# Kernel optimization log

Hardware: AMD Instinct MI355X
Metric: run time of the kernel (lower is better)

Reference implementation:

```python
import math
import jax
import jax.numpy as jnp
from jax import lax

D_MODEL = 1024
BATCH = 8
SEQ = 4096
DEPTH = 2

MEM_LEN = 256
EPS = 1e-6
NEG_INF = -1e30
FORCE_SCORE = 1e4

POOL_WIDTH = D_MODEL // 2
POOL_WINDOWS = (2, 4, 8, 16)
POOL_GROUPS = len(POOL_WINDOWS)
POOL_GROUP_DIM = POOL_WIDTH // POOL_GROUPS
DN_WIDTH = D_MODEL - POOL_WIDTH
DN_HEAD_DIM = 128
DN_HEADS = DN_WIDTH // DN_HEAD_DIM
DN_CONV = 4
DN_CHUNK = 64
A_SIZES = (POOL_WIDTH, DN_WIDTH, DN_WIDTH, DN_WIDTH, DN_WIDTH, DN_HEADS, DN_HEADS)
IN_A_COLS = POOL_WIDTH + 4 * DN_WIDTH + 2 * DN_HEADS

NSA_HEAD_DIM = 64
NSA_HEADS = D_MODEL // NSA_HEAD_DIM
NSA_GROUPS = 4
NSA_REP = NSA_HEADS // NSA_GROUPS
NSA_KV = NSA_GROUPS * NSA_HEAD_DIM
CMP_LEN = 32
CMP_STRIDE = 16
CMP_HIDDEN = 2 * NSA_HEAD_DIM
SLC_LEN = 64
SLC_TOP = 16
WINDOW = 512
NSA_QBLOCK = 32
C_SIZES = (D_MODEL, NSA_KV, NSA_KV, NSA_KV, NSA_KV, NSA_KV, NSA_KV, 3 * NSA_HEADS)
IN_C_COLS = D_MODEL + 6 * NSA_KV + 3 * NSA_HEADS

XA_HEADS = 4
XA_HEAD_DIM = D_MODEL // XA_HEADS
FF_DIM = 4 * D_MODEL

N_EVEN = (DEPTH + 1) // 2
N_ODD = DEPTH // 2


def rmsnorm(x, g):
    xf = x.astype(jnp.float32)
    y = xf * lax.rsqrt(jnp.mean(xf * xf, axis=-1, keepdims=True) + EPS)
    return (y * g.astype(jnp.float32)).astype(x.dtype)


def l2norm(x):
    return x * lax.rsqrt(jnp.sum(x * x, axis=-1, keepdims=True) + EPS)


def alibi_slopes(n_heads):
    h = jnp.arange(1, n_heads + 1, dtype=jnp.float32)
    return jnp.exp2(-8.0 * h / n_heads)


def split_cols(z, sizes):
    outs, start = [], 0
    for n in sizes:
        outs.append(z[..., start:start + n])
        start += n
    return outs


def causal_depthwise_conv(x, w):
    width, ch = w.shape
    return lax.conv_general_dilated(
        x, w[:, None, :].astype(x.dtype), window_strides=(1,), padding=[(width - 1, 0)],
        dimension_numbers=('NWC', 'WIO', 'NWC'), feature_group_count=ch)


def multiscale_pool(u, pool_w, pool_scale):
    b, s, _ = u.shape
    uf = u.astype(jnp.float32)
    pos1 = jnp.arange(1, s + 1, dtype=jnp.float32)[None, :, None]
    outs = []
    for gi, win in enumerate(POOL_WINDOWS):
        ug = uf[..., gi * POOL_GROUP_DIM:(gi + 1) * POOL_GROUP_DIM]
        csum = jnp.pad(jnp.cumsum(ug, axis=1), ((0, 0), (1, 0), (0, 0)))
        lower = jnp.pad(csum, ((0, 0), (win - 1, 0), (0, 0)))[:, :s]
        mean = (csum[:, 1:] - lower) / jnp.minimum(pos1, float(win))
        outs.append(mean - ug)
    y = jnp.stack(outs, axis=2)
    y = jnp.einsum('bsgc,gcd->bsgd', y, pool_w.astype(jnp.float32)).reshape(b, s, POOL_WIDTH)
    return (y * pool_scale.astype(jnp.float32)).astype(u.dtype)


def gated_delta_rule(q, k, v, beta, log_decay):
    b, h, s, dk = q.shape
    dv = v.shape[-1]
    c = DN_CHUNK
    n = s // c
    q = q * (dk ** -0.5)
    q, k, v = (a.reshape(b, h, n, c, a.shape[-1]) for a in (q, k, v))
    beta = beta.reshape(b, h, n, c)
    gc = jnp.cumsum(log_decay.reshape(b, h, n, c), axis=-1)
    causal = jnp.tril(jnp.ones((c, c), dtype=bool))
    strict = jnp.tril(jnp.ones((c, c), dtype=bool), -1)
    diff = gc[..., :, None] - gc[..., None, :]
    decay_mat = jnp.where(causal, jnp.exp(jnp.where(causal, diff, 0.0)), 0.0)
    kb = k * beta[..., None]
    a_low = jnp.where(strict, jnp.einsum('bhnid,bhnjd->bhnij', kb, k) * decay_mat, 0.0)
    eye = jnp.eye(c, dtype=jnp.float32)
    t_mat = lax.linalg.triangular_solve(eye + a_low, jnp.broadcast_to(eye, a_low.shape),
                                        left_side=True, lower=True, unit_diagonal=True)
    w_c = jnp.matmul(t_mat, kb * jnp.exp(gc)[..., None])
    u_c = jnp.matmul(t_mat, v * beta[..., None])
    attn = jnp.where(causal, jnp.einsum('bhnid,bhnjd->bhnij', q, k) * decay_mat, 0.0)

    def step(state, xs):
        q_i, k_i, w_i, u_i, attn_i, gc_i = xs
        v_new = u_i - jnp.matmul(w_i, state)
        o_i = jnp.matmul(q_i * jnp.exp(gc_i)[..., None], state) + jnp.matmul(attn_i, v_new)
        g_last = gc_i[..., -1]
        k_dec = k_i * jnp.exp(g_last[..., None] - gc_i)[..., None]
        state = state * jnp.exp(g_last)[..., None, None] + jnp.einsum('bhcd,bhce->bhde', k_dec, v_new)
        return state, o_i

    xs = tuple(jnp.moveaxis(a, 2, 0) for a in (q, k, w_c, u_c, attn, gc))
    state0 = jnp.zeros((b, h, dk, dv), jnp.float32)
    _, o = lax.scan(step, state0, xs)
    return jnp.moveaxis(o, 0, 2).reshape(b, h, s, dv)


def gated_deltanet(q, k, v, gate, beta_logit, alpha_logit, conv_w, a_log, dt_bias, o_norm):
    b, s, _ = q.shape
    f32 = jnp.float32
    qkv = jax.nn.silu(causal_depthwise_conv(jnp.concatenate([q, k, v], axis=-1), conv_w))
    qkv = jnp.transpose(qkv.astype(f32).reshape(b, s, 3, DN_HEADS, DN_HEAD_DIM), (2, 0, 3, 1, 4))
    qh, kh, vh = l2norm(qkv[0]), l2norm(qkv[1]), qkv[2]
    beta = jnp.transpose(jax.nn.sigmoid(beta_logit.astype(f32)), (0, 2, 1))
    log_decay = -jnp.exp(a_log.astype(f32)) * jax.nn.softplus(alpha_logit.astype(f32) + dt_bias.astype(f32))
    o = gated_delta_rule(qh, kh, vh, beta, jnp.transpose(log_decay, (0, 2, 1)))
    o = jnp.transpose(o, (0, 2, 1, 3))
    o = rmsnorm(o, o_norm) * jax.nn.silu(gate.astype(f32).reshape(b, s, DN_HEADS, DN_HEAD_DIM))
    return o.reshape(b, s, DN_WIDTH).astype(q.dtype)


def pool_delta_mixer(h, w_in, pool_w, pool_scale, conv_w, a_log, dt_bias, o_norm, w_out):
    z = h @ w_in
    u, q, k, v, gate, beta_l, alpha_l = split_cols(z, A_SIZES)
    y_pool = multiscale_pool(u, pool_w, pool_scale)
    y_dn = gated_deltanet(q, k, v, gate, beta_l, alpha_l, conv_w, a_log, dt_bias, o_norm)
    return jnp.concatenate([y_pool, y_dn], axis=-1) @ w_out


def compress_kv(kv, pe, w1, w2):
    b, s, g, d = kv.shape
    n_str = s // CMP_STRIDE
    per = CMP_LEN // CMP_STRIDE
    n_cmp = n_str - per + 1
    c = kv.reshape(b, n_str, CMP_STRIDE, g, d)
    blocks = jnp.concatenate([c[:, j:j + n_cmp] for j in range(per)], axis=2)
    blocks = blocks + pe[None, None, :, None, :].astype(kv.dtype)
    flat = jnp.transpose(blocks, (0, 1, 3, 2, 4)).reshape(b, n_cmp, g, CMP_LEN * d)
    return jax.nn.silu(flat @ w1) @ w2


def nsa_attention(q, kc, vc, ks, vs, kw, vw, gate_logit, pe_k, w1_k, w2_k, pe_v, w1_v, w2_v):
    b, s, _ = q.shape
    dt = q.dtype
    f32 = jnp.float32
    g_, r_, d_ = NSA_GROUPS, NSA_REP, NSA_HEAD_DIM
    qh = q.reshape(b, s, g_, r_, d_)
    ck = compress_kv(kc.reshape(b, s, g_, d_), pe_k, w1_k, w2_k)
    cv = compress_kv(vc.reshape(b, s, g_, d_), pe_v, w1_v, w2_v)
    n_cmp = ck.shape[1]
    n_slc = s // SLC_LEN
    top_n = min(SLC_TOP, n_slc)
    ks_b = jnp.transpose(ks.reshape(b, n_slc, SLC_LEN, g_, d_), (0, 3, 1, 2, 4))
    vs_b = jnp.transpose(vs.reshape(b, n_slc, SLC_LEN, g_, d_), (0, 3, 1, 2, 4))
    kw_p = jnp.pad(kw.reshape(b, s, g_, d_), ((0, 0), (WINDOW, 0), (0, 0), (0, 0)))
    vw_p = jnp.pad(vw.reshape(b, s, g_, d_), ((0, 0), (WINDOW, 0), (0, 0), (0, 0)))
    gates = jax.nn.sigmoid(gate_logit.astype(f32)).reshape(b, s, g_, r_, 3)
    slopes = alibi_slopes(NSA_HEADS).reshape(g_, r_)
    scale = d_ ** -0.5
    c_lo = jnp.arange(n_cmp) * CMP_STRIDE
    cmp_end = c_lo + CMP_LEN - 1
    s_lo = jnp.arange(n_slc) * SLC_LEN
    overlap = jnp.clip(jnp.minimum(c_lo[:, None] + CMP_LEN, s_lo[None, :] + SLC_LEN)
                       - jnp.maximum(c_lo[:, None], s_lo[None, :]), 0, None).astype(f32) / CMP_LEN
    blk = jnp.arange(n_slc)
    in_blk = jnp.arange(SLC_LEN)
    win_off = jnp.arange(WINDOW + NSA_QBLOCK)
    b_idx = jnp.arange(b)[:, None, None, None]
    g_idx = jnp.arange(g_)[None, :, None, None]

    def one_block(i):
        q0 = i * NSA_QBLOCK
        qb = lax.dynamic_slice_in_dim(qh, q0, NSA_QBLOCK, axis=1)
        t = q0 + jnp.arange(NSA_QBLOCK)
        dist_c = (t[:, None] - cmp_end[None, :]).astype(f32)
        ok_c = dist_c >= 0
        sc = jnp.einsum('bqgrd,bcgd->bgrqc', qb, ck).astype(f32) * scale
        sc = jnp.where(ok_c, sc - slopes[:, :, None, None] * dist_c, NEG_INF)
        p_cmp = jnp.where(jnp.any(ok_c, axis=-1)[:, None], jax.nn.softmax(sc, axis=-1), 0.0)
        o_cmp = jnp.einsum('bgrqc,bcgd->bqgrd', p_cmp.astype(dt), cv)
        imp = jnp.einsum('bgrqc,cn->bgqn', p_cmp, overlap)
        cur = t[:, None] // SLC_LEN
        forced = (blk[None, :] == 0) | (blk[None, :] == cur) | (blk[None, :] == cur - 1)
        causal_blk = blk[None, :] * SLC_LEN <= t[:, None]
        imp = jnp.where(forced, FORCE_SCORE, jnp.where(causal_blk, imp, -1.0))
        _, idx = lax.top_k(imp, top_n)
        kg = ks_b[b_idx, g_idx, idx]
        vg = vs_b[b_idx, g_idx, idx]
        dist_s = (t[None, None, :, None, None] - (idx[..., None] * SLC_LEN + in_blk)).astype(f32)
        ss = jnp.einsum('bqgrd,bgqnld->bgrqnl', qb, kg).astype(f32) * scale
        ss = jnp.where(dist_s[:, :, None] >= 0,
                       ss - slopes[None, :, :, None, None, None] * dist_s[:, :, None], NEG_INF)
        p_slc = jax.nn.softmax(ss.reshape(b, g_, r_, NSA_QBLOCK, -1), axis=-1).reshape(ss.shape)
        o_slc = jnp.einsum('bgrqnl,bgqnld->bqgrd', p_slc.astype(dt), vg)
        kwb = lax.dynamic_slice_in_dim(kw_p, q0, WINDOW + NSA_QBLOCK, axis=1)
        vwb = lax.dynamic_slice_in_dim(vw_p, q0, WINDOW + NSA_QBLOCK, axis=1)
        kpos = q0 - WINDOW + win_off
        dist_w = t[:, None] - kpos[None, :]
        ok_w = (dist_w >= 0) & (dist_w < WINDOW) & (kpos[None, :] >= 0)
        sw = jnp.einsum('bqgrd,bkgd->bgrqk', qb, kwb).astype(f32) * scale
        sw = jnp.where(ok_w, sw - slopes[:, :, None, None] * dist_w.astype(f32), NEG_INF)
        p_win = jax.nn.softmax(sw, axis=-1)
        o_win = jnp.einsum('bgrqk,bkgd->bqgrd', p_win.astype(dt), vwb)
        gb = lax.dynamic_slice_in_dim(gates, q0, NSA_QBLOCK, axis=1)
        o = gb[..., 0:1] * o_cmp + gb[..., 1:2] * o_slc + gb[..., 2:3] * o_win
        return o.reshape(b, NSA_QBLOCK, NSA_HEADS * d_).astype(dt)

    out = lax.map(one_block, jnp.arange(s // NSA_QBLOCK))
    return jnp.moveaxis(out, 0, 1).reshape(b, s, NSA_HEADS * d_)
# ... rest of the reference not shown
```

## Files before the change

kernel.hip:

```cpp
#include <hip/hip_runtime.h>
#include <hip/hip_cooperative_groups.h>
#include <cstdio>
#include <cstdint>
namespace cg = cooperative_groups;
namespace pg8 {
#define PG8_LAS __attribute__((address_space(3)))
typedef unsigned short bf16_t;
typedef short bf16x8 __attribute__((ext_vector_type(8)));
typedef float f32x4 __attribute__((ext_vector_type(4)));
typedef unsigned u32x4 __attribute__((ext_vector_type(4)));
constexpr int BM = 256, BK = 64, HALF = 128, HTB = HALF * BK * 2  , STAGE_BYTES = 8 * HTB, NXCD = 8, WGM = 8;

__host__ __device__ __forceinline__ int lds_byte(int r, int c) { const int st = (r >> 4) * 2 + (c >> 5), rr = r & 15, cc = c & 31, ob = rr * 64 + cc * 2; return st * 1024 + (ob ^ (((ob >> 9) & 1) << 5)); }
__host__ __device__ __forceinline__ void stage_rc(int b, int& R, int& C) { const int st = b / 1024, sb = b % 1024, swz = sb ^ (((sb >> 9) & 1) << 5); R = (st >> 1) * 16 + swz / 64; C = (st & 1) * 32 + (swz % 64) / 2; }
__host__ __device__ __forceinline__ int perm32(int rho) { const int n = rho >> 4, i = rho & 15; return 8 * (i >> 2) + 4 * n + (i & 3); }

struct Unit { int pm, pn, ui, kind; };
struct Gemm { const bf16_t* A; const bf16_t* Bt; int M, N, K; const bf16_t* A2 = nullptr; const bf16_t* Bt2 = nullptr; };

struct StaticOrder {
    int nM, nN, nwg, G, c;
    __host__ __device__ void init(int M, int N, int G_, int c_) { nM = M / BM; nN = N / BM; nwg = nM * nN; G = G_; c = c_; }
    __host__ __device__ bool next(int i, Unit& u) const {
        const long L = (long)i * G + c; if (L >= nwg) return false;
// ... 231 lines not shown
        for (int ai = 0; ai < 2; ++ai)
#pragma unroll
            for (int m = 0; m < 4; ++m) { const int row = row0 + ai * HALF + m * 16; const float sc = rs[256 * u.ui + ai * HALF + wr * 64 + m * 16 + fr];
                if (u.pn < 4) { bf16_t* rowp = q + (size_t)row * 1024 + col0; const float sq = sc * 0.18033688011112042f;
#pragma unroll
                    for (int bj = 0; bj < 2; ++bj) *(u32x4*)(rowp + bj * HALF) = pack8(acc[ai][bj][m][0] * sq, acc[ai][bj][m][1] * sq);
                } else if (u.pn < 10) { const int b = row >> 12, s = row & 4095;
#pragma unroll
                    for (int bj = 0; bj < 2; ++bj) { const int cp = col0 + bj * HALF - 1024, kind = cp >> 8, g = (cp >> 6) & 3, d = cp & 63;
                        *(u32x4*)(kv + (size_t)kind * ((size_t)32768 * 256) + ((size_t)((b * 4 + g) * 4096 + s)) * 64 + d) = pack8(acc[ai][bj][m][0] * sc, acc[ai][bj][m][1] * sc); }
                } else { const int cl = wc * 32 + 8 * fq; if (cl < 48) { *(f32x4*)(gates + (size_t)row * 48 + cl) = acc[ai][0][m][0] * sc; *(f32x4*)(gates + (size_t)row * 48 + cl + 4) = acc[ai][0][m][1] * sc; } } }
    }
};
template <class E0, class E1> struct EpiDual {
    static constexpr bool PERM = true, AFTER_DRAIN = false;
    E0 e0; E1 e1;
    __device__ __forceinline__ void operator()(const f32x4 (&acc)[2][2][4][2], const Unit& u, int wr, int wc, int fr, int fq) const { if (u.kind) e1(acc, u, wr, wc, fr, fq); else e0(acc, u, wr, wc, fr, fq); }
};
}
#define LAS __attribute__((address_space(3)))
typedef unsigned short bf16;
typedef float f32x4 __attribute__((ext_vector_type(4)));
typedef unsigned v4u __attribute__((ext_vector_type(4)));
typedef unsigned v2u __attribute__((ext_vector_type(2)));
typedef short bf16x8 __attribute__((ext_vector_type(8)));
typedef float f32x16 __attribute__((ext_vector_type(16)));
typedef short v4i16 __attribute__((ext_vector_type(4)));
typedef float f32x2_t __attribute__((ext_vector_type(2))); typedef __bf16 bf16x2_t __attribute__((ext_vector_type(2)));
__device__ __forceinline__ unsigned cvtpk(float lo, float hi) { f32x2_t v = {lo, hi}; bf16x2_t b = __builtin_convertvector(v, bf16x2_t); return __builtin_bit_cast(unsigned, b); }

constexpr int NWAVES = 8, NTHR = 512;
constexpr int T = 32768, SEQ = 4096, DM = 1024, FF = 4096;
constexpr int LDS_BYTES = 147456;
constexpr float EPS = 1e-6f;

enum { I_X = 0, I_MEM, I_A_LN, I_A_WIN, I_A_POOLW, I_A_POOLS, I_A_CONV, I_A_ALOG, I_A_DTB, I_A_ONORM, I_A_WOUT,
       I_C_LN, I_C_WIN, I_C_PEK, I_C_W1K, I_C_W2K, I_C_PEV, I_C_W1V, I_C_W2V, I_C_WOUT,
       I_XA_LN, I_XA_MLN, I_XA_WQ, I_XA_WK, I_XA_WV, I_XA_WO, I_FF_LN, I_FF_W1, I_FF_W2, I_FLN, N_IN };

constexpr size_t MiB = (size_t)1 << 20;
constexpr size_t WS_AIN = 0, WS_AOUT = 6 * MiB, WS_CIN = 8 * MiB, WS_COUT = 14 * MiB, WS_XQ = 16 * MiB, WS_XKV = 20 * MiB, WS_XO = 28 * MiB;
constexpr size_t WS_F1 = 32 * MiB, WS_F2 = 48 * MiB, WS_CMPK = 64 * MiB, WS_CMPV = 64 * MiB + 512 * 1024, WS_CBIAS = 65 * MiB;
constexpr size_t WS_MEMH = 66 * MiB, WS_MEMKV = 74 * MiB, WS_SS = 90 * MiB, WS_BA = 92 * MiB, WS_GATES = 93 * MiB, WS_CK = 99 * MiB, WS_CV = 100 * MiB;
constexpr size_t WS_P01K = 101 * MiB, WS_P01V = 109 * MiB, WS_POOLW = 117 * MiB;
constexpr size_t WS_Z = 120 * MiB, WS_Y = 280 * MiB, WS_QXA = 344 * MiB, WS_XH = 408 * MiB, WS_HMID = 120 * MiB, WS_END = 489 * MiB;
constexpr size_t KV_KIND = (size_t)T * 256;

struct Params { const float* in[N_IN]; float* out; unsigned char* ws; int ph_lo, ph_hi; };

__device__ __forceinline__ float bf2f(unsigned v) { return __uint_as_float(v << 16); }
__device__ __forceinline__ unsigned f2bf(float f) { unsigned u = __float_as_uint(f); return (u + 0x7fffu + ((u >> 16) & 1u)) >> 16; }
__device__ __forceinline__ unsigned pk2(float lo, float hi) { return f2bf(lo) | (f2bf(hi) << 16); }
__device__ __forceinline__ float wave_sum(float v) {
#pragma unroll
    for (int o = 1; o < 64; o <<= 1) v += __shfl_xor(v, o);
    return v;
}
__device__ __forceinline__ float wave_max(float v) {
#pragma unroll
    for (int o = 1; o < 64; o <<= 1) v = fmaxf(v, __shfl_xor(v, o));
    return v;
}
__device__ __forceinline__ float silu_f(float x) { return x / (1.f + __expf(-x)); }
__device__ __forceinline__ float sigmoid_f(float x) { return 1.f / (1.f + __expf(-x)); }
#define LDS_WAIT() asm volatile("s_waitcnt lgkmcnt(0)" ::: "memory")

__device__ __forceinline__ void transpose_item(const float* W, int K, int N, int ld, const float* gain, bf16* WT, int row_off, LAS float* scr, int item, int lane) {
    const int nblk = N / 32, kb = item / nblk, nb = item % nblk, k0 = 64 * kb, n0 = 32 * nb;
#pragma unroll
    for (int i = 0; i < 8; ++i) { const int kk = 8 * i + (lane >> 3), nn = (lane & 7) * 4; f32x4 v = *(const f32x4*)(W + (size_t)(k0 + kk) * ld + n0 + nn); if (gain) v = v * gain[k0 + kk];
        scr[kk * 33 + nn] = v.x; scr[kk * 33 + nn + 1] = v.y; scr[kk * 33 + nn + 2] = v.z; scr[kk * 33 + nn + 3] = v.w; }
    LDS_WAIT();
    const int c = lane & 7;
#pragma unroll
    for (int j = 0; j < 4; ++j) { const int n = (lane >> 3) + 8 * j; const LAS float* s = scr + (8 * c) * 33 + n;
        v4u o; o.x = pk2(s[0 * 33], s[1 * 33]); o.y = pk2(s[2 * 33], s[3 * 33]); o.z = pk2(s[4 * 33], s[5 * 33]); o.w = pk2(s[6 * 33], s[7 * 33]);
        *(v4u*)(WT + (size_t)(row_off + n0 + n) * K + k0 + 8 * c) = o; }
    LDS_WAIT();
}
#define TJOB(W_, K_, N_, LD_, G_, WT_, RO_) { const int ni_ = ((K_) / 64) * ((N_) / 32); if (r < ni_) { transpose_item((W_), (K_), (N_), (LD_), (G_), (WT_), (RO_), scr, r, lane); continue; } r -= ni_; }

__device__ __forceinline__ void phase_prologue(const Params& P, LAS unsigned char* lds) {
    int tid_l = threadIdx.x; asm volatile("" : "+v"(tid_l)); const int tid = tid_l, lane = tid & 63, wave = tid >> 6;
    const int gw = blockIdx.x * NWAVES + wave, NGW = gridDim.x * NWAVES;
    unsigned char* ws = P.ws;
    LAS float* scr = (LAS float*)(lds + wave * 16384);
    constexpr int NITEMS = 1280 + 512 + 1280 + 512 + 4 * 512 + 512 + 2048 + 2048 + 4 * 64;
    for (int it = gw; it < NITEMS; it += NGW) {
        int r = it;
        TJOB(P.in[I_A_WIN], 1024, 2560, 2568, P.in[I_A_LN], (bf16*)(ws + WS_AIN), 0)
        TJOB(P.in[I_A_WOUT], 1024, 1024, 1024, nullptr, (bf16*)(ws + WS_AOUT), 0)
        TJOB(P.in[I_C_WIN], 1024, 2560, 2608, P.in[I_C_LN], (bf16*)(ws + WS_CIN), 0)
        TJOB(P.in[I_XA_WQ], 1024, 1024, 1024, P.in[I_XA_LN], (bf16*)(ws + WS_XQ), 0)
        TJOB(P.in[I_XA_WK], 1024, 1024, 1024, P.in[I_XA_MLN], (bf16*)(ws + WS_XKV), 0)
        TJOB(P.in[I_XA_WV], 1024, 1024, 1024, P.in[I_XA_MLN], (bf16*)(ws + WS_XKV), 1024)
        TJOB(P.in[I_XA_WK] + 1048576, 1024, 1024, 1024, P.in[I_XA_MLN] + 1024, (bf16*)(ws + WS_XKV) + 2097152, 0)
        TJOB(P.in[I_XA_WV] + 1048576, 1024, 1024, 1024, P.in[I_XA_MLN] + 1024, (bf16*)(ws + WS_XKV) + 2097152, 1024)
        TJOB(P.in[I_XA_WO], 1024, 1024, 1024, nullptr, (bf16*)(ws + WS_XO), 0)
        TJOB(P.in[I_FF_W1], 1024, 4096, 4096, P.in[I_FF_LN], (bf16*)(ws + WS_F1), 0)
        TJOB(P.in[I_FF_W2], 4096, 1024, 1024, nullptr, (bf16*)(ws + WS_F2), 0)
        TJOB(P.in[I_C_W1K], 1024, 128, 128, nullptr, (bf16*)(ws + WS_CMPK), 0)
        TJOB(P.in[I_C_W1K] + 131072, 1024, 128, 128, nullptr, (bf16*)(ws + WS_CMPK), 128)
        TJOB(P.in[I_C_W1V], 1024, 128, 128, nullptr, (bf16*)(ws + WS_CMPV), 0)
        TJOB(P.in[I_C_W1V] + 131072, 1024, 128, 128, nullptr, (bf16*)(ws + WS_CMPV), 128)
    }
    const int gt = blockIdx.x * NTHR + tid, NGT = gridDim.x * NTHR;
    for (int i = gt; i < 56 * 1024; i += NGT) { const int j = i >> 10, kk = i & 1023;
        if (j < 8) ((bf16*)(ws + WS_AIN))[(size_t)(2560 + j) * 1024 + kk] = (bf16)f2bf(P.in[I_A_LN][kk] * P.in[I_A_WIN][(size_t)kk * 2568 + 2560 + j]);
        else ((bf16*)(ws + WS_CIN))[(size_t)(2560 + j - 8) * 1024 + kk] = (bf16)f2bf(P.in[I_C_LN][kk] * P.in[I_C_WIN][(size_t)kk * 2608 + 2560 + j - 8]); }
    for (int i = gt; i < (248 + 208) * 128; i += NGT) { const int row = i >> 7, pc = i & 127; const v4u z4 = {0u, 0u, 0u, 0u};
        if (row < 248) *(v4u*)((bf16*)(ws + WS_AIN) + (size_t)(2568 + row) * 1024 + pc * 8) = z4; else *(v4u*)((bf16*)(ws + WS_CIN) + (size_t)(2608 + row - 248) * 1024 + pc * 8) = z4; }
    for (int i = gt; i < 4 * 128 * 128; i += NGT) { const int g = i >> 14, d = (i >> 7) & 127, c = i & 127; ((bf16*)(ws + WS_POOLW))[i] = (bf16)f2bf(P.in[I_A_POOLW][(size_t)g * 16384 + c * 128 + d] * P.in[I_A_POOLS][g * 128 + d]); }
    if (gw < 256) { const int n = gw & 127; const float* pe = gw < 128 ? P.in[I_C_PEK] : P.in[I_C_PEV]; const float* w1 = gw < 128 ? P.in[I_C_W1K] : P.in[I_C_W1V];
        float s = 0.f;
#pragma unroll 8
        for (int j = 0; j < 32; ++j) { const int i = lane + 64 * j; s += pe[i] * w1[(size_t)i * 128 + n]; }
        s = wave_sum(s); if (lane == 0) ((float*)(ws + WS_CBIAS))[gw] = s; }
    { bf16* xh = (bf16*)(ws + WS_XH); float* ss = (float*)(ws + WS_SS);
      for (int m0 = gw; m0 < T; m0 += 4 * NGW) { f32x4 v[4][4];
#pragma unroll
          for (int u = 0; u < 4; ++u) { const int m = m0 + u * NGW; if (m < T) { const f32x4* xr = (const f32x4*)(P.in[I_X] + (size_t)m * DM) + lane;
#pragma unroll
                  for (int j = 0; j < 4; ++j) v[u][j] = xr[64 * j]; } }
#pragma unroll
          for (int u = 0; u < 4; ++u) { const int m = m0 + u * NGW; if (m >= T) break; float s = 0.f;
#pragma unroll
              for (int j = 0; j < 4; ++j) s += (v[u][j].x * v[u][j].x + v[u][j].y * v[u][j].y) + (v[u][j].z * v[u][j].z + v[u][j].w * v[u][j].w);
              s = wave_sum(s);
              v2u* o8 = (v2u*)(xh + (size_t)m * DM) + lane;
#pragma unroll
              for (int j = 0; j < 4; ++j) { v2u w; w.x = pk2(v[u][j].x, v[u][j].y); w.y = pk2(v[u][j].z, v[u][j].w); o8[64 * j] = w; }
              if (lane < 16) ss[(size_t)m * 16 + lane] = lane == 0 ? s : 0.f; } } }
    { bf16* mh = (bf16*)(ws + WS_MEMH);
      for (int m = gw; m < 2048; m += NGW) { const f32x4* xr = (const f32x4*)(P.in[I_MEM] + (size_t)m * DM) + lane; f32x4 v[4]; float s = 0.f;
#pragma unroll
          for (int j = 0; j < 4; ++j) { v[j] = xr[64 * j]; s += (v[j].x * v[j].x + v[j].y * v[j].y) + (v[j].z * v[j].z + v[j].w * v[j].w); }
          const float rs = rsqrtf(wave_sum(s) * (1.f / DM) + EPS);
          v2u* o8 = (v2u*)(mh + (size_t)m * DM) + lane;
#pragma unroll
          for (int j = 0; j < 4; ++j) { v2u w; w.x = pk2(v[j].x * rs, v[j].y * rs); w.y = pk2(v[j].z * rs, v[j].w * rs); o8[64 * j] = w; } } }
}

__device__ __forceinline__ void phase_conv_late(const Params& P, LAS unsigned char* lds, int gw, int NGW) {
    const int tid = threadIdx.x, lane = tid & 63, wave = tid >> 6; unsigned char* ws = P.ws;
    LAS float* scr = (LAS float*)(lds + wave * 16384);
    constexpr int NITEMS = 512 + 512 + 512 + 2048 + 2048;
    for (int it = gw; it < NITEMS; it += NGW) {
        int r = it;
        TJOB(P.in[I_C_WOUT], 1024, 1024, 1024, nullptr, (bf16*)(ws + WS_COUT), 0)
        TJOB(P.in[I_XA_WQ] + 1048576, 1024, 1024, 1024, P.in[I_XA_LN] + 1024, (bf16*)(ws + WS_XQ) + 1048576, 0)
        TJOB(P.in[I_XA_WO] + 1048576, 1024, 1024, 1024, nullptr, (bf16*)(ws + WS_XO) + 1048576, 0)
        TJOB(P.in[I_FF_W1] + 4194304, 1024, 4096, 4096, P.in[I_FF_LN] + 1024, (bf16*)(ws + WS_F1) + 4194304, 0)
        TJOB(P.in[I_FF_W2] + 4194304, 4096, 1024, 1024, nullptr, (bf16*)(ws + WS_F2) + 4194304, 0)
    }
}
__device__ __forceinline__ void phase_gates(const Params& P, LAS unsigned char* lds, int gw, int NGW) {
    const int tid = threadIdx.x, lane = tid & 63; unsigned char* ws = P.ws;
    const bf16* wg = (const bf16*)(ws + WS_CIN) + (size_t)2560 * 1024; const bf16* xh = (const bf16*)(ws + WS_XH); const float* ss = (const float*)(ws + WS_SS); float* gates = (float*)(ws + WS_GATES);
    for (int p = tid; p < 48 * 128; p += NTHR) *(LAS v4u*)(lds + p * 16) = *(const v4u*)(wg + (size_t)p * 8);
    __syncthreads();
    for (int rg = gw; rg < T / 16; rg += NGW) { const int t0 = rg * 16;
        f32x4 acc[3] = {{0.f, 0.f, 0.f, 0.f}, {0.f, 0.f, 0.f, 0.f}, {0.f, 0.f, 0.f, 0.f}};
        const bf16* ap = xh + (size_t)(t0 + (lane & 15)) * DM + 8 * (lane >> 4); LAS const unsigned char* bp = lds + (lane & 15) * 2048 + (lane >> 4) * 16;
#pragma unroll 4
        for (int ks = 0; ks < 32; ++ks) { const bf16x8 a = *(const bf16x8*)(ap + 32 * ks);
#pragma unroll
            for (int ct = 0; ct < 3; ++ct) acc[ct] = __builtin_amdgcn_mfma_f32_16x16x32_bf16(a, *(const LAS bf16x8*)(bp + ct * 32768 + ks * 64), acc[ct], 0, 0, 0); }
#pragma unroll
        for (int r = 0; r < 4; ++r) { const int t = t0 + 4 * (lane >> 4) + r; const float rs = pg8::row_rstd(ss, t);
#pragma unroll
            for (int ct = 0; ct < 3; ++ct) gates[(size_t)t * 48 + ct * 16 + (lane & 15)] = acc[ct][r] * rs; } }
    __syncthreads();
}
__device__ __forceinline__ void phase_final(const Params& P) {
    const int tid = threadIdx.x, lane = tid & 63, wave = tid >> 6;
    const int gw = blockIdx.x * NWAVES + wave, NGW = gridDim.x * NWAVES;
    const float* ss = (const float*)(P.ws + WS_SS); const bf16* xh = (const bf16*)(P.ws + WS_XH);
    for (int m = gw; m < T; m += NGW) { f32x4* orow = (f32x4*)(P.out + (size_t)m * DM); const f32x4* gr = (const f32x4*)P.in[I_FLN];
        const float rs = pg8::row_rstd(ss, m);
#pragma unroll
        for (int j = 0; j < 2; ++j) { const v4u p = *(const v4u*)(xh + (size_t)m * DM + (j * 64 + lane) * 8); const f32x4 g0 = gr[(j * 64 + lane) * 2], g1 = gr[(j * 64 + lane) * 2 + 1];
            orow[(j * 64 + lane) * 2] = (f32x4){bf2f(p.x & 0xffff) * rs * g0.x, bf2f(p.x >> 16) * rs * g0.y, bf2f(p.y & 0xffff) * rs * g0.z, bf2f(p.y >> 16) * rs * g0.w};
            orow[(j * 64 + lane) * 2 + 1] = (f32x4){bf2f(p.z & 0xffff) * rs * g1.x, bf2f(p.z >> 16) * rs * g1.y, bf2f(p.w & 0xffff) * rs * g1.z, bf2f(p.w >> 16) * rs * g1.w}; } }
}
__device__ __forceinline__ void phase_pool(const Params& P, LAS unsigned char* lds) {
    int tid_l = threadIdx.x; asm volatile("" : "+v"(tid_l)); const int tid = tid_l, lane = tid & 63, wave = tid >> 6; const int g = blockIdx.x & 3, win = 2 << g;
    const bf16* z = (const bf16*)(P.ws + WS_Z); bf16* y = (bf16*)(P.ws + WS_Y);
    LAS unsigned short* ur = (LAS unsigned short*)lds;
    LAS unsigned char* yp = lds + 20480;
    const int nt = wave & 3, mt = wave >> 2, q = lane & 31, h = lane >> 5;
    bf16x8 bfr[8];
    { const bf16* bt = (const bf16*)(P.ws + WS_POOLW) + (size_t)g * 16384 + (size_t)(nt * 32 + q) * 128 + 8 * h;
#pragma unroll
      for (int ks = 0; ks < 8; ++ks) bfr[ks] = *(const bf16x8*)(bt + 16 * ks); }
    v4u pre[3];
#define POOL_LOAD(it_) { const int t0_ = ((it_) >> 2) * 64, s0_ = t0_ & (SEQ - 1); _Pragma("unroll") for (int j = 0; j < 3; ++j) { const int p = tid + 512 * j, row = p >> 4, pc = p & 15; pre[j] = (v4u){0u, 0u, 0u, 0u}; \
        if (p < 79 * 16 && s0_ + row - 15 >= 0) pre[j] = *(const v4u*)(z + (size_t)(t0_ + row - 15) * 2560 + g * 128 + pc * 8); } }
    int it = blockIdx.x; if (it < 2048) POOL_LOAD(it)
    for (; it < 2048; it += gridDim.x) { const int t0 = (it >> 2) * 64, s0 = t0 & (SEQ - 1);
#pragma unroll
// ... 22 lines not shown
    __syncthreads();
}
__device__ __forceinline__ void dn_naive_item(const Params& P, LAS unsigned char* lds, int item) {
    int tid_l = threadIdx.x; asm volatile("" : "+v"(tid_l)); const int tid = tid_l, lane = tid & 63, wave = tid >> 6; const int b = item >> 2, h = item & 3;
    const bf16* z = (const bf16*)(P.ws + WS_Z); bf16* y = (bf16*)(P.ws + WS_Y); const float* ba = (const float*)(P.ws + WS_BA);
    LAS float* qs = (LAS float*)lds; LAS float* ks = qs + 8192; LAS float* vs = ks + 8192; LAS float* ot = vs + 8192; LAS float* bet = ot + 8192; LAS float* egs = bet + 64;
    const float* cw = P.in[I_A_CONV];
    const float a_exp = __expf(P.in[I_A_ALOG][h]), dtb = P.in[I_A_DTB][h];
    float Sreg[32];
#pragma unroll
    for (int i = 0; i < 32; ++i) Sreg[i] = 0.f;
    const int kq = tid & 3, dv = tid >> 2;
    for (int n = 0; n < 64; ++n) {
        const int sb = n * 64; const size_t rb = (size_t)b * SEQ;
        for (int idx = tid; idx < 64 * 384; idx += NTHR) { const int tl = idx / 384, cc = idx % 384, part = cc >> 7, d = cc & 127; const int ch = part * 512 + h * 128 + d, s = sb + tl; float a = 0.f;
#pragma unroll
            for (int kk = 0; kk < 4; ++kk) { const int sp = s - 3 + kk; if (sp >= 0) a += cw[kk * 1536 + ch] * bf2f(z[(rb + sp) * 2560 + 512 + ch]); }
            qs[part * 8192 + tl * 128 + d] = silu_f(a); }
        if (tid < 64) { const size_t t = rb + sb + tid; const float bl = ba[t * 8 + h], al = ba[t * 8 + 4 + h] + dtb; const float sp = al > 20.f ? al : log1pf(__expf(al));
            bet[tid] = sigmoid_f(bl); egs[tid] = __expf(-a_exp * sp); }
        __syncthreads();
        for (int r = wave * 16; r < wave * 16 + 16; ++r) { LAS float* row = qs + (r >> 6) * 8192 + (r & 63) * 128; const float a = row[lane], c2 = row[lane + 64];
            const float sc = rsqrtf(wave_sum(a * a + c2 * c2) + EPS); row[lane] = a * sc; row[lane + 64] = c2 * sc; }
        __syncthreads();
        for (int tl = 0; tl < 64; ++tl) {
            float kr[32], kS = 0.f;
#pragma unroll
            for (int i = 0; i < 8; ++i) { const f32x4 v = *(const LAS f32x4*)(ks + tl * 128 + kq * 32 + 4 * i); kr[4 * i] = v.x; kr[4 * i + 1] = v.y; kr[4 * i + 2] = v.z; kr[4 * i + 3] = v.w; }
#pragma unroll
            for (int i = 0; i < 32; ++i) kS += kr[i] * Sreg[i];
            kS += __shfl_xor(kS, 1); kS += __shfl_xor(kS, 2);
            const float e = egs[tl], cf = bet[tl] * (vs[tl * 128 + dv] - e * kS);
            float o = 0.f;
#pragma unroll
            for (int i = 0; i < 8; ++i) { const f32x4 qv = *(const LAS f32x4*)(qs + tl * 128 + kq * 32 + 4 * i);
                Sreg[4 * i] = e * Sreg[4 * i] + kr[4 * i] * cf; Sreg[4 * i + 1] = e * Sreg[4 * i + 1] + kr[4 * i + 1] * cf; Sreg[4 * i + 2] = e * Sreg[4 * i + 2] + kr[4 * i + 2] * cf; Sreg[4 * i + 3] = e * Sreg[4 * i + 3] + kr[4 * i + 3] * cf;
                o += (qv.x * Sreg[4 * i] + qv.y * Sreg[4 * i + 1]) + (qv.z * Sreg[4 * i + 2] + qv.w * Sreg[4 * i + 3]); }
            o += __shfl_xor(o, 1); o += __shfl_xor(o, 2);
            if (kq == 0) ot[tl * 128 + dv] = o * 0.08838834764831845f;
        }
        __syncthreads();
        for (int tl = wave * 8; tl < wave * 8 + 8; ++tl) { const float a = ot[tl * 128 + lane], c2 = ot[tl * 128 + lane + 64]; const float rs = rsqrtf(wave_sum(a * a + c2 * c2) * (1.f / 128.f) + EPS);
            const size_t t = rb + sb + tl; const float g0 = bf2f(z[t * 2560 + 2048 + h * 128 + lane]), g1 = bf2f(z[t * 2560 + 2048 + h * 128 + lane + 64]);
            y[t * DM + 512 + h * 128 + lane] = (bf16)f2bf(a * rs * P.in[I_A_ONORM][lane] * silu_f(g0));
            y[t * DM + 512 + h * 128 + lane + 64] = (bf16)f2bf(c2 * rs * P.in[I_A_ONORM][lane + 64] * silu_f(g1)); }
        __syncthreads();
    }
}

__device__ __forceinline__ void phase_xatt_naive(const Params& P, LAS unsigned char* lds, int l) {
    int tid_l = threadIdx.x; asm volatile("" : "+v"(tid_l)); const int tid = tid_l, lane = tid & 63, wave = tid >> 6;
    const int gw = blockIdx.x * NWAVES + wave, NGW = gridDim.x * NWAVES;
    const bf16* qx = (const bf16*)(P.ws + WS_QXA); const bf16* kv = (const bf16*)(P.ws + WS_MEMKV) + (size_t)l * 2048 * 2048; bf16* y = (bf16*)(P.ws + WS_Y);
    LAS float* qf = (LAS float*)(lds + wave * 8192); LAS float* pw = qf + 1024;
    for (int t = gw; t < T; t += NGW) { const int b = t >> 12;
        { const v4u a = *(const v4u*)(qx + (size_t)t * DM + lane * 16), c = *(const v4u*)(qx + (size_t)t * DM + lane * 16 + 8); LAS float* d = qf + lane * 16;
          d[0] = bf2f(a.x & 0xffff); d[1] = bf2f(a.x >> 16); d[2] = bf2f(a.y & 0xffff); d[3] = bf2f(a.y >> 16); d[4] = bf2f(a.z & 0xffff); d[5] = bf2f(a.z >> 16); d[6] = bf2f(a.w & 0xffff); d[7] = bf2f(a.w >> 16);
          d[8] = bf2f(c.x & 0xffff); d[9] = bf2f(c.x >> 16); d[10] = bf2f(c.y & 0xffff); d[11] = bf2f(c.y >> 16); d[12] = bf2f(c.z & 0xffff); d[13] = bf2f(c.z >> 16); d[14] = bf2f(c.w & 0xffff); d[15] = bf2f(c.w >> 16); }
        LDS_WAIT();
        for (int hh = 0; hh < 4; ++hh) { float sc[4];
#pragma unroll
            for (int i = 0; i < 4; ++i) { const bf16* kr = kv + (size_t)(b * 256 + lane + 64 * i) * 2048 + hh * 256; float s = 0.f;
                for (int c8 = 0; c8 < 32; ++c8) { const v4u kk = *(const v4u*)(kr + c8 * 8); const f32x4 q0 = *(const LAS f32x4*)(qf + hh * 256 + c8 * 8), q1 = *(const LAS f32x4*)(qf + hh * 256 + c8 * 8 + 4);
                    s += (q0.x * bf2f(kk.x & 0xffff) + q0.y * bf2f(kk.x >> 16)) + (q0.z * bf2f(kk.y & 0xffff) + q0.w * bf2f(kk.y >> 16)) + (q1.x * bf2f(kk.z & 0xffff) + q1.y * bf2f(kk.z >> 16)) + (q1.z * bf2f(kk.w & 0xffff) + q1.w * bf2f(kk.w >> 16)); }
                sc[i] = s * 0.0625f; }
            const float mx = wave_max(fmaxf(fmaxf(sc[0], sc[1]), fmaxf(sc[2], sc[3])));
            float ps = 0.f;
#pragma unroll
            for (int i = 0; i < 4; ++i) { sc[i] = __expf(sc[i] - mx); ps += sc[i]; }
            const float inv = 1.f / wave_sum(ps);
#pragma unroll
            for (int i = 0; i < 4; ++i) pw[lane + 64 * i] = sc[i] * inv;
            LDS_WAIT();
            float o0 = 0.f, o1 = 0.f, o2 = 0.f, o3 = 0.f; const bf16* vb = kv + (size_t)(b * 256) * 2048 + 1024 + hh * 256 + lane * 4;
            for (int j = 0; j < 256; ++j) { const v2u vv = *(const v2u*)(vb + (size_t)j * 2048); const float p = pw[j];
                o0 += p * bf2f(vv.x & 0xffff); o1 += p * bf2f(vv.x >> 16); o2 += p * bf2f(vv.y & 0xffff); o3 += p * bf2f(vv.y >> 16); }
            v2u w; w.x = pk2(o0, o1); w.y = pk2(o2, o3); *(v2u*)(y + (size_t)t * DM + hh * 256 + lane * 4) = w;
            LDS_WAIT();
        }
    }
}

__device__ __forceinline__ void cmpfin_bg(const Params& P, LAS unsigned char* lds, int kvs, int bg) {
    const int tid = threadIdx.x, lane = tid & 63, wave = tid >> 6;
    const float* p01 = (const float*)(P.ws + (kvs ? WS_P01V : WS_P01K)) + (size_t)bg * 256 * 256; const float* bias = (const float*)(P.ws + WS_CBIAS) + kvs * 128; const float* w2 = P.in[kvs ? I_C_W2V : I_C_W2K];
    bf16* outp = (bf16*)(P.ws + (kvs ? WS_CV : WS_CK)) + (size_t)bg * 256 * 64;
    LAS float* hb = (LAS float*)(lds + wave * 1024);
    unsigned w2p[64];
#pragma unroll
    for (int j = 0; j < 64; ++j) w2p[j] = pk2(w2[(2 * j) * 64 + lane], w2[(2 * j + 1) * 64 + lane]);
    for (int c = wave; c < 255; c += NWAVES) {
#pragma unroll
        for (int i = 0; i < 2; ++i) { const int j = lane + 64 * i; hb[j] = silu_f(p01[(size_t)c * 256 + j] + p01[(size_t)(c + 1) * 256 + 128 + j] + bias[j]); }
        LDS_WAIT();
        float o0 = 0.f, o1 = 0.f;
#pragma unroll
        for (int j = 0; j < 128; j += 4) { if ((j & 31) == 0) __builtin_amdgcn_sched_barrier(0); const f32x4 hv = *(const LAS f32x4*)(hb + j); const unsigned wa = w2p[j >> 1], wb = w2p[(j >> 1) + 1];
            o0 += hv.x * bf2f(wa & 0xffff) + hv.z * bf2f(wb & 0xffff); o1 += hv.y * __uint_as_float(wa & 0xffff0000u) + hv.w * __uint_as_float(wb & 0xffff0000u); }
        outp[(size_t)c * 64 + lane] = (bf16)f2bf(o0 + o1);
        LDS_WAIT();
    }
}
__device__ __forceinline__ void dot4(const bf16* kr, const LAS float* qf, float (&s)[4]) {
    s[0] = s[1] = s[2] = s[3] = 0.f;
#pragma unroll
    for (int c8 = 0; c8 < 8; ++c8) { const v4u kk = *(const v4u*)(kr + c8 * 8);
        const float k0 = bf2f(kk.x & 0xffff), k1 = bf2f(kk.x >> 16), k2 = bf2f(kk.y & 0xffff), k3 = bf2f(kk.y >> 16), k4 = bf2f(kk.z & 0xffff), k5 = bf2f(kk.z >> 16), k6 = bf2f(kk.w & 0xffff), k7 = bf2f(kk.w >> 16);
#pragma unroll
        for (int r = 0; r < 4; ++r) { const f32x4 q0 = *(const LAS f32x4*)(qf + r * 64 + c8 * 8), q1 = *(const LAS f32x4*)(qf + r * 64 + c8 * 8 + 4);
            s[r] += ((q0.x * k0 + q0.y * k1) + (q0.z * k2 + q0.w * k3)) + ((q1.x * k4 + q1.y * k5) + (q1.z * k6 + q1.w * k7)); } }
}
__device__ __forceinline__ void phase_nsa_naive(const Params& P, LAS unsigned char* lds) {
    int tid_l = threadIdx.x; asm volatile("" : "+v"(tid_l)); const int tid = tid_l, lane = tid & 63, wave = tid >> 6;
    const int gw = blockIdx.x * NWAVES + wave, NGW = gridDim.x * NWAVES;
    const bf16* qb = (const bf16*)(P.ws + WS_Z); const bf16* kvb = qb + (size_t)T * 1024;
    const bf16* ck = (const bf16*)(P.ws + WS_CK); const bf16* cv = (const bf16*)(P.ws + WS_CV);
    const float* gates = (const float*)(P.ws + WS_GATES); bf16* y = (bf16*)(P.ws + WS_Y);
    LAS float* qf = (LAS float*)(lds + wave * 8192); LAS float* pc = qf + 256; LAS float* ps = pc + 1024;
    for (int it = gw; it < 4 * T; it += NGW) {
        const int t = it & 4095, g = (it >> 12) & 3, b = it >> 14; const size_t tg = (size_t)b * SEQ + t; const int bg = b * 4 + g;
        float slope[4];
#pragma unroll
        for (int r = 0; r < 4; ++r) slope[r] = exp2f(-0.5f * (float)(g * 4 + r + 1));
#pragma unroll
        for (int r = 0; r < 4; ++r) qf[r * 64 + lane] = bf2f(qb[tg * 1024 + g * 256 + r * 64 + lane]);
        LDS_WAIT();
        const int ncv = t >= 31 ? ((t - 31) >> 4) + 1 : 0;
#pragma unroll 1
        for (int cc = 0; cc < 4; ++cc) { const int c = lane + 64 * cc; float s[4] = {0.f, 0.f, 0.f, 0.f};
            if (cc * 64 < ncv) dot4(ck + ((size_t)bg * 256 + c) * 64, qf, s);
#pragma unroll
            for (int r = 0; r < 4; ++r) pc[r * 256 + c] = c < ncv ? s[r] * 0.125f - slope[r] * (float)(t - (16 * c + 31)) : -INFINITY; }
        LDS_WAIT();
#pragma unroll 1
        for (int r = 0; r < 4; ++r) { float v0 = pc[r * 256 + lane], v1 = pc[r * 256 + lane + 64], v2 = pc[r * 256 + lane + 128], v3 = pc[r * 256 + lane + 192];
            const float mx = wave_max(fmaxf(fmaxf(v0, v1), fmaxf(v2, v3)));
            v0 = lane < ncv ? __expf(v0 - mx) : 0.f; v1 = lane + 64 < ncv ? __expf(v1 - mx) : 0.f; v2 = lane + 128 < ncv ? __expf(v2 - mx) : 0.f; v3 = lane + 192 < ncv ? __expf(v3 - mx) : 0.f;
            const float sm = wave_sum((v0 + v1) + (v2 + v3)); const float inv = ncv > 0 ? 1.f / sm : 0.f;
            pc[r * 256 + lane] = v0 * inv; pc[r * 256 + lane + 64] = v1 * inv; pc[r * 256 + lane + 128] = v2 * inv; pc[r * 256 + lane + 192] = v3 * inv; }
        LDS_WAIT();
        float osum[4];
        { float ocmp[4] = {0.f, 0.f, 0.f, 0.f};
          const bf16* cvp = cv + (size_t)bg * 256 * 64 + lane;
#pragma unroll 2
          for (int c = 0; c < ncv; ++c) { const float v = bf2f(cvp[c * 64]);
#pragma unroll
              for (int r = 0; r < 4; ++r) ocmp[r] += pc[r * 256 + c] * v; }
#pragma unroll
          for (int r = 0; r < 4; ++r) osum[r] = sigmoid_f(gates[tg * 48 + (g * 4 + r) * 3]) * ocmp[r]; }
        unsigned long long mask;
        { const int n = lane, cur = t >> 6; float imp = 0.f;
#pragma unroll
          for (int r = 0; r < 4; ++r) { const f32x4 v = *(const LAS f32x4*)(pc + r * 256 + 4 * n); imp += v.x + v.y + v.z + 0.5f * v.w; if (n > 0) imp += 0.5f * pc[r * 256 + 4 * n - 1]; }
          const bool forced = (n == 0) || (n == cur) || (n == cur - 1);
          const float val = forced ? 1e4f : (n <= cur ? imp : -1.f);
          int rank = 0;
#pragma unroll 4
          for (int m = 0; m < 64; ++m) { const float vm = __shfl(val, m); rank += (vm > val || (vm == val && m < n)) ? 1 : 0; }
          mask = __ballot(rank < 16 && n <= cur); }
#pragma unroll 1
        for (int br = 0; br < 2; ++br) {
            const bf16* kp = kvb + (size_t)(br == 0 ? 2 : 4) * KV_KIND + (size_t)bg * SEQ * 64; const bf16* vp = kvb + (size_t)(br == 0 ? 3 : 5) * KV_KIND + (size_t)bg * SEQ * 64;
            float m_[4] = {-INFINITY, -INFINITY, -INFINITY, -INFINITY}, l_[4] = {0.f, 0.f, 0.f, 0.f}, acc[4] = {0.f, 0.f, 0.f, 0.f};
            const int jlo = br == 0 ? 0 : (t >= 511 ? t - 511 : 0);
            unsigned long long todo = br == 0 ? mask : 0ull; int j0 = jlo & ~63;
#pragma unroll 1
            for (;;) {
                if (br == 0) { if (!todo) break; j0 = (__ffsll((long long)todo) - 1) * 64; todo &= todo - 1; } else { if (j0 > t) break; }
                const int j = j0 + lane; const bool valid = j >= jlo && j <= t;
                float s[4]; dot4(kp + (size_t)j * 64, qf, s);
#pragma unroll
                for (int r = 0; r < 4; ++r) { const float sv = valid ? s[r] * 0.125f - slope[r] * (float)(t - j) : -INFINITY; const float mn = fmaxf(m_[r], wave_max(sv));
                    const float p = valid ? __expf(sv - mn) : 0.f; const float f = __expf(m_[r] - mn); l_[r] = l_[r] * f + wave_sum(p); acc[r] *= f; m_[r] = mn; ps[r * 64 + lane] = p; }
                LDS_WAIT();
                const bf16* vr = vp + (size_t)j0 * 64 + lane;
#pragma unroll 2
                for (int jj = 0; jj < 64; jj += 4) { const float v0 = bf2f(vr[jj * 64]), v1 = bf2f(vr[(jj + 1) * 64]), v2 = bf2f(vr[(jj + 2) * 64]), v3 = bf2f(vr[(jj + 3) * 64]);
#pragma unroll
                    for (int r = 0; r < 4; ++r) { const f32x4 pv = *(const LAS f32x4*)(ps + r * 64 + jj); acc[r] += (pv.x * v0 + pv.y * v1) + (pv.z * v2 + pv.w * v3); } }
                LDS_WAIT();
                if (br == 1) j0 += 64;
            }
#pragma unroll
            for (int r = 0; r < 4; ++r) osum[r] += sigmoid_f(gates[tg * 48 + (g * 4 + r) * 3 + 1 + br]) * (acc[r] / l_[r]);
// ... 654 lines not shown
```

Before: 2.867 ms.

## Use MFMA for compressed-block second MLP layer and split prologue roles

The compression MLP's second layer (128->64 per compressed block) moves from a per-wave scalar dot product with weights held in registers to a block-wide MFMA 32x32x16 bf16 matmul. The SiLU hidden activations and the transposed W2 are staged in LDS as bf16 first. Separately, the prologue reserves the last 32 blocks for the small elementwise and bias jobs, and the remaining blocks handle the weight transposes and x/mem conversion, so the two kinds of work overlap instead of running one after the other. The cost is bf16 rounding of the hidden activations, extra block-wide syncs, and an assumption about how many waves and how much LDS each block has.

```diff
diff --git a/kernel.hip b/kernel.hip
--- a/kernel.hip
+++ b/kernel.hip
@@ -337,7 +337,8 @@
 
 __device__ __forceinline__ void phase_prologue(const Params& P, LAS unsigned char* lds) {
     int tid_l = threadIdx.x; asm volatile("" : "+v"(tid_l)); const int tid = tid_l, lane = tid & 63, wave = tid >> 6;
-    const int gw = blockIdx.x * NWAVES + wave, NGW = gridDim.x * NWAVES;
+    constexpr int NSMALL = 32; const bool small_role = (int)blockIdx.x >= (int)gridDim.x - NSMALL;
+    const int gw = small_role ? 0x40000000 : (int)blockIdx.x * NWAVES + wave, NGW = ((int)gridDim.x - NSMALL) * NWAVES;
     unsigned char* ws = P.ws;
     LAS float* scr = (LAS float*)(lds + wave * 16384);
     constexpr int NITEMS = 1280 + 512 + 1280 + 512 + 4 * 512 + 512 + 2048 + 2048 + 4 * 64;
@@ -359,18 +360,18 @@
         TJOB(P.in[I_C_W1V], 1024, 128, 128, nullptr, (bf16*)(ws + WS_CMPV), 0)
         TJOB(P.in[I_C_W1V] + 131072, 1024, 128, 128, nullptr, (bf16*)(ws + WS_CMPV), 128)
     }
-    const int gt = blockIdx.x * NTHR + tid, NGT = gridDim.x * NTHR;
+    const int gt = small_role ? ((int)blockIdx.x - ((int)gridDim.x - NSMALL)) * NTHR + tid : 0x40000000, NGT = NSMALL * NTHR; const int gws = gt >> 6;
     for (int i = gt; i < 56 * 1024; i += NGT) { const int j = i >> 10, kk = i & 1023;
         if (j < 8) ((bf16*)(ws + WS_AIN))[(size_t)(2560 + j) * 1024 + kk] = (bf16)f2bf(P.in[I_A_LN][kk] * P.in[I_A_WIN][(size_t)kk * 2568 + 2560 + j]);
         else ((bf16*)(ws + WS_CIN))[(size_t)(2560 + j - 8) * 1024 + kk] = (bf16)f2bf(P.in[I_C_LN][kk] * P.in[I_C_WIN][(size_t)kk * 2608 + 2560 + j - 8]); }
     for (int i = gt; i < (248 + 208) * 128; i += NGT) { const int row = i >> 7, pc = i & 127; const v4u z4 = {0u, 0u, 0u, 0u};
         if (row < 248) *(v4u*)((bf16*)(ws + WS_AIN) + (size_t)(2568 + row) * 1024 + pc * 8) = z4; else *(v4u*)((bf16*)(ws + WS_CIN) + (size_t)(2608 + row - 248) * 1024 + pc * 8) = z4; }
     for (int i = gt; i < 4 * 128 * 128; i += NGT) { const int g = i >> 14, d = (i >> 7) & 127, c = i & 127; ((bf16*)(ws + WS_POOLW))[i] = (bf16)f2bf(P.in[I_A_POOLW][(size_t)g * 16384 + c * 128 + d] * P.in[I_A_POOLS][g * 128 + d]); }
-    if (gw < 256) { const int n = gw & 127; const float* pe = gw < 128 ? P.in[I_C_PEK] : P.in[I_C_PEV]; const float* w1 = gw < 128 ? P.in[I_C_W1K] : P.in[I_C_W1V];
+    if (gws < 256) { const int n = gws & 127; const float* pe = gws < 128 ? P.in[I_C_PEK] : P.in[I_C_PEV]; const float* w1 = gws < 128 ? P.in[I_C_W1K] : P.in[I_C_W1V];
         float s = 0.f;
 #pragma unroll 8
         for (int j = 0; j < 32; ++j) { const int i = lane + 64 * j; s += pe[i] * w1[(size_t)i * 128 + n]; }
-        s = wave_sum(s); if (lane == 0) ((float*)(ws + WS_CBIAS))[gw] = s; }
+        s = wave_sum(s); if (lane == 0) ((float*)(ws + WS_CBIAS))[gws] = s; }
     { bf16* xh = (bf16*)(ws + WS_XH); float* ss = (float*)(ws + WS_SS);
       for (int m0 = gw; m0 < T; m0 += 4 * NGW) { f32x4 v[4][4];
 #pragma unroll
@@ -559,24 +560,30 @@
 }
 
 __device__ __forceinline__ void cmpfin_bg(const Params& P, LAS unsigned char* lds, int kvs, int bg) {
-    const int tid = threadIdx.x, lane = tid & 63, wave = tid >> 6;
+    const int tid = threadIdx.x, lane = tid & 63, wave = tid >> 6, q = lane & 31, h = lane >> 5;
     const float* p01 = (const float*)(P.ws + (kvs ? WS_P01V : WS_P01K)) + (size_t)bg * 256 * 256; const float* bias = (const float*)(P.ws + WS_CBIAS) + kvs * 128; const float* w2 = P.in[kvs ? I_C_W2V : I_C_W2K];
     bf16* outp = (bf16*)(P.ws + (kvs ? WS_CV : WS_CK)) + (size_t)bg * 256 * 64;
-    LAS float* hb = (LAS float*)(lds + wave * 1024);
-    unsigned w2p[64];
-#pragma unroll
-    for (int j = 0; j < 64; ++j) w2p[j] = pk2(w2[(2 * j) * 64 + lane], w2[(2 * j + 1) * 64 + lane]);
-    for (int c = wave; c < 255; c += NWAVES) {
-#pragma unroll
-        for (int i = 0; i < 2; ++i) { const int j = lane + 64 * i; hb[j] = silu_f(p01[(size_t)c * 256 + j] + p01[(size_t)(c + 1) * 256 + 128 + j] + bias[j]); }
-        LDS_WAIT();
-        float o0 = 0.f, o1 = 0.f;
-#pragma unroll
-        for (int j = 0; j < 128; j += 4) { if ((j & 31) == 0) __builtin_amdgcn_sched_barrier(0); const f32x4 hv = *(const LAS f32x4*)(hb + j); const unsigned wa = w2p[j >> 1], wb = w2p[(j >> 1) + 1];
-            o0 += hv.x * bf2f(wa & 0xffff) + hv.z * bf2f(wb & 0xffff); o1 += hv.y * __uint_as_float(wa & 0xffff0000u) + hv.w * __uint_as_float(wb & 0xffff0000u); }
-        outp[(size_t)c * 64 + lane] = (bf16)f2bf(o0 + o1);
-        LDS_WAIT();
-    }
+    LAS unsigned char* Hb = lds;
+    LAS unsigned char* Wt = lds + 69632;
+    for (int p = tid; p < 256 * 16; p += NTHR) { const int c = p >> 4, j0 = (p & 15) * 8; v4u w = {0u, 0u, 0u, 0u};
+        if (c < 255) { const f32x4 a0 = *(const f32x4*)(p01 + (size_t)c * 256 + j0), a1 = *(const f32x4*)(p01 + (size_t)c * 256 + j0 + 4), b0 = *(const f32x4*)(p01 + (size_t)(c + 1) * 256 + 128 + j0), b1 = *(const f32x4*)(p01 + (size_t)(c + 1) * 256 + 128 + j0 + 4);
+            const f32x4 c0 = *(const f32x4*)(bias + j0), c1 = *(const f32x4*)(bias + j0 + 4);
+            w.x = cvtpk(silu_f(a0.x + b0.x + c0.x), silu_f(a0.y + b0.y + c0.y)); w.y = cvtpk(silu_f(a0.z + b0.z + c0.z), silu_f(a0.w + b0.w + c0.w));
+            w.z = cvtpk(silu_f(a1.x + b1.x + c1.x), silu_f(a1.y + b1.y + c1.y)); w.w = cvtpk(silu_f(a1.z + b1.z + c1.z), silu_f(a1.w + b1.w + c1.w)); }
+        *(LAS v4u*)(Hb + c * 272 + j0 * 2) = w; }
+    for (int p = tid; p < 128 * 64; p += NTHR) { const int j = p >> 6, d = p & 63; *(LAS unsigned short*)(Wt + d * 272 + j * 2) = (unsigned short)f2bf(w2[p]); }
+    __syncthreads();
+#pragma unroll
+    for (int dt = 0; dt < 2; ++dt) { f32x16 acc;
+#pragma unroll
+        for (int r = 0; r < 16; ++r) acc[r] = 0.f;
+#pragma unroll
+        for (int ks = 0; ks < 8; ++ks) acc = __builtin_amdgcn_mfma_f32_32x32x16_bf16(*(const LAS bf16x8*)(Wt + (dt * 32 + q) * 272 + ks * 32 + h * 16), *(const LAS bf16x8*)(Hb + (wave * 32 + q) * 272 + ks * 32 + h * 16), acc, 0, 0, 0);
+        const int c = wave * 32 + q;
+        if (c < 255) {
+#pragma unroll
+            for (int a = 0; a < 4; ++a) { v2u w; w.x = cvtpk(acc[4 * a], acc[4 * a + 1]); w.y = cvtpk(acc[4 * a + 2], acc[4 * a + 3]); *(v2u*)(outp + (size_t)c * 64 + dt * 32 + 8 * a + 4 * h) = w; } } }
+    __syncthreads();
 }
 __device__ __forceinline__ void dot4(const bf16* kr, const LAS float* qf, float (&s)[4]) {
     s[0] = s[1] = s[2] = s[3] = 0.f;
```

Result: no change. 2.839 ms (-1.0%).
